# Kernel optimization log

Measured on AMD Instinct MI355X. Metric: run time of the kernel, lower is better.

The kernel has to match this reference:

```python
"""One layer of a bidirectional hybrid encoder trunk (Hymba-style parallel head groups).

Inputs:
  x   (BATCH, SEQ, D_MODEL) float32 residual stream; tokens lie on a grid of GRID_W columns
  mem (BATCH, N_MEM, D_MODEL) float32 fixed memory tokens, shared by every layer
  per-layer parameters stacked on a leading DEPTH axis
Output:
  (BATCH, SEQ, D_MODEL)

Per layer:
  h = RMSNorm(x); one combined projection h @ w_in whose columns are split into three head groups:
    A) 2-D neighbourhood attention (8 heads x 128): each query attends to the clamped
       min(8,ROWS) x 16 grid window, keys/values gathered per 128-query block, learned
       per-head 2-D relative position bias
    B) bidirectional S5 diagonal SSM: 32 channel groups of 16, each driving one 64-dim
       complex-diagonal MIMO state, ZOH discretisation, associative scan forward and
       backward (separate parameters), Re(C h) summed over directions + D*u, then GELU + GLU
    C) cross-attention (4 heads x 128) into the 256 memory tokens
  each group output RMS-normalised, concatenated, one output projection, post-RMSNorm, residual add;
  then sandwich-normalised squared-ReLU MLP (hidden 4*D_MODEL).
"""
import math
import jax, jax.numpy as jnp
from jax import lax

D_MODEL = 2048
BATCH = 1
SEQ = 16384
DEPTH = 1

GRID_W = 64
WIN_H = 8
WIN_W = 16
Q_BLOCK = 128
HEAD_DIM = 128
NA_WIDTH = D_MODEL // 2
NA_HEADS = NA_WIDTH // HEAD_DIM
SSM_WIDTH = D_MODEL // 4
SSM_CH = 16
SSM_GROUPS = SSM_WIDTH // SSM_CH
SSM_STATE = 64
MEM_WIDTH = D_MODEL // 4
MEM_HEADS = 4
MEM_HEAD_DIM = MEM_WIDTH // MEM_HEADS
N_MEM = 256
MIX_WIDTH = NA_WIDTH + SSM_WIDTH + MEM_WIDTH
IN_WIDTH = 3 * NA_WIDTH + SSM_WIDTH + MEM_WIDTH
D_FF = 4 * D_MODEL
EPS = 1e-6
DT_MIN = 1e-3
DT_MAX = 1e-1
LAM_RE_MAX = -1e-4


def rmsnorm(x, g):
    xf = x.astype(jnp.float32)
    y = xf * lax.rsqrt(jnp.mean(xf * xf, axis=-1, keepdims=True) + EPS)
    return (y * g.astype(jnp.float32)).astype(x.dtype)


def neighbourhood_tables(S):
    """Key indices (S, kh*kw) of each query's clamped grid window and flat bias offsets."""
    rows = S // GRID_W
    kh = min(WIN_H, rows)
    kw = min(WIN_W, GRID_W)
    t = jnp.arange(S, dtype=jnp.int32)
    r = t // GRID_W
    c = t % GRID_W
    rs = jnp.clip(r - kh // 2, 0, rows - kh)
    cs = jnp.clip(c - kw // 2, 0, GRID_W - kw)
    kr = rs[:, None, None] + jnp.arange(kh, dtype=jnp.int32)[None, :, None]
    kc = cs[:, None, None] + jnp.arange(kw, dtype=jnp.int32)[None, None, :]
    nbr = (kr * GRID_W + kc).reshape(S, kh * kw)
    off = ((kr - r[:, None, None] + WIN_H - 1) * (2 * WIN_W - 1)
           + (kc - c[:, None, None] + WIN_W - 1)).reshape(S, kh * kw)
    return nbr, off


def neighbourhood_attention(q, k, v, rpb):
    B, S, H, Dh = q.shape
    nbr, off = neighbourhood_tables(S)
    nk = nbr.shape[1]
    nb = S // Q_BLOCK
    rpb_flat = rpb.reshape(H, -1).astype(jnp.float32)
    scale = Dh ** -0.5
    qb = q.reshape(B, nb, Q_BLOCK, H, Dh).transpose(1, 0, 2, 3, 4)

    def block(args):
        q_blk, idx, bidx = args
        k_g = k[:, idx]
        v_g = v[:, idx]
        s = jnp.einsum('bqhd,bqkhd->bhqk', q_blk, k_g,
                       preferred_element_type=jnp.float32) * scale + rpb_flat[:, bidx][None]
        p = jax.nn.softmax(s, axis=-1).astype(v.dtype)
        return jnp.einsum('bhqk,bqkhd->bqhd', p, v_g)

    out = lax.map(block, (qb, nbr.reshape(nb, Q_BLOCK, nk), off.reshape(nb, Q_BLOCK, nk)))
    return out.transpose(1, 0, 2, 3, 4).reshape(B, S, H * Dh)


def s5_direction(u, lam_re, lam_im, log_dt, b_re, b_im, c_re, c_im, reverse):
    lam = lax.complex(jnp.minimum(lam_re.astype(jnp.float32), LAM_RE_MAX),
                      lam_im.astype(jnp.float32))
    dt = jnp.exp(log_dt.astype(jnp.float32))[:, None]
    lam_bar = jnp.exp(lam * dt)
    b = lax.complex(b_re.astype(jnp.float32), b_im.astype(jnp.float32))
    b_bar = ((lam_bar - 1.0) / lam)[..., None] * b
    bu = jnp.einsum('bsgc,gpc->bsgp', u.astype(jnp.complex64), b_bar)
    a = jnp.broadcast_to(lam_bar, bu.shape)

    def combine(e1, e2):
        a1, x1 = e1
        a2, x2 = e2
        return a1 * a2, a2 * x1 + x2

    _, h = lax.associative_scan(combine, (a, bu), axis=1, reverse=reverse)
    c = lax.complex(c_re.astype(jnp.float32), c_im.astype(jnp.float32))
    return jnp.einsum('bsgp,gcp->bsgc', h, c).real


def s5_mixer(u_flat, lam_re, lam_im, log_dt, b_re, b_im, c_re, c_im, d, w_glu, b_glu):
    B, S, _ = u_flat.shape
    u = u_flat.reshape(B, S, SSM_GROUPS, SSM_CH).astype(jnp.float32)
    y_f = s5_direction(u, lam_re[0], lam_im[0], log_dt[0], b_re[0], b_im[0], c_re[0], c_im[0], False)
    y_b = s5_direction(u, lam_re[1], lam_im[1], log_dt[1], b_re[1], b_im[1], c_re[1], c_im[1], True)
    y = (y_f + y_b + d.astype(jnp.float32) * u).reshape(B, S, SSM_WIDTH)
    y = jax.nn.gelu(y)
    y = y * jax.nn.sigmoid(y @ w_glu.astype(jnp.float32) + b_glu.astype(jnp.float32))
    return y.astype(u_flat.dtype)


def memory_cross_attention(q_flat, mem, mem_norm, w_mem_kv):
    B, S, _ = q_flat.shape
    q = q_flat.reshape(B, S, MEM_HEADS, MEM_HEAD_DIM)
    kv = rmsnorm(mem, mem_norm) @ w_mem_kv
    M = kv.shape[1]
    k, v = jnp.split(kv, 2, axis=-1)
    k = k.reshape(B, M, MEM_HEADS, MEM_HEAD_DIM)
    v = v.reshape(B, M, MEM_HEADS, MEM_HEAD_DIM)
    s = jnp.einsum('bshd,bmhd->bhsm', q, k, preferred_element_type=jnp.float32) * MEM_HEAD_DIM ** -0.5
    p = jax.nn.softmax(s, axis=-1).astype(v.dtype)
    return jnp.einsum('bhsm,bmhd->bshd', p, v).reshape(B, S, MEM_WIDTH)


def setup_inputs(seed: int = 0) -> dict:
    key = jax.random.key(seed)
    ks = jax.random.split(key, 32)
    L = DEPTH
    f32 = jnp.float32

    def dense(k, shape, fan_in):
        return jax.random.normal(k, shape, f32) * fan_in ** -0.5

    def gain(k, shape):
        return 1.0 + 0.02 * jax.random.normal(k, shape, f32)

    n = jnp.arange(SSM_STATE, dtype=f32)
    G, P, Cg = SSM_GROUPS, SSM_STATE, SSM_CH
    return {
        "x": jax.random.normal(ks[0], (BATCH, SEQ, D_MODEL), f32),
        "mem": jax.random.normal(ks[1], (BATCH, N_MEM, D_MODEL), f32),
        "norm_mix_pre": gain(ks[2], (L, D_MODEL)),
        "w_in": dense(ks[3], (L, D_MODEL, IN_WIDTH), D_MODEL),
        "na_rpb": 0.02 * jax.random.normal(ks[4], (L, NA_HEADS, 2 * WIN_H - 1, 2 * WIN_W - 1), f32),
        "ssm_lam_re": -0.5 + 0.01 * jax.random.normal(ks[5], (L, 2, G, P), f32),
        "ssm_lam_im": math.pi * n + 0.01 * jax.random.normal(ks[6], (L, 2, G, P), f32),
        "ssm_log_dt": jax.random.uniform(ks[7], (L, 2, G), f32, math.log(DT_MIN), math.log(DT_MAX)),
        "ssm_b_re": dense(ks[8], (L, 2, G, P, Cg), 2 * Cg),
        "ssm_b_im": dense(ks[9], (L, 2, G, P, Cg), 2 * Cg),
        "ssm_c_re": dense(ks[10], (L, 2, G, Cg, P), 2 * P),
        "ssm_c_im": dense(ks[11], (L, 2, G, Cg, P), 2 * P),
        "ssm_d": jax.random.normal(ks[12], (L, G, Cg), f32),
        "w_glu": dense(ks[13], (L, SSM_WIDTH, SSM_WIDTH), SSM_WIDTH),
        "b_glu": 0.01 * jax.random.normal(ks[14], (L, SSM_WIDTH), f32),
        "mem_norm": gain(ks[15], (L, D_MODEL)),
        "w_mem_kv": dense(ks[16], (L, D_MODEL, 2 * MEM_WIDTH), D_MODEL),
        "out_norm_na": gain(ks[17], (L, NA_WIDTH)),
        "out_norm_ssm": gain(ks[18], (L, SSM_WIDTH)),
        "out_norm_mem": gain(ks[19], (L, MEM_WIDTH)),
        "w_out": dense(ks[20], (L, MIX_WIDTH, D_MODEL), MIX_WIDTH),
        "norm_mix_post": gain(ks[21], (L, D_MODEL)),
        "norm_mlp_pre": gain(ks[22], (L, D_MODEL)),
        "w_ff1": dense(ks[23], (L, D_MODEL, D_FF), D_MODEL),
        "w_ff2": dense(ks[24], (L, D_FF, D_MODEL), D_FF),
        "norm_mlp_post": gain(ks[25], (L, D_MODEL)),
    }


def reference(x, mem, norm_mix_pre, w_in, na_rpb, ssm_lam_re, ssm_lam_im, ssm_log_dt,
              ssm_b_re, ssm_b_im, ssm_c_re, ssm_c_im, ssm_d, w_glu, b_glu, mem_norm,
              w_mem_kv, out_norm_na, out_norm_ssm, out_norm_mem, w_out, norm_mix_post,
              norm_mlp_pre, w_ff1, w_ff2, norm_mlp_post):
    B, S, _ = x.shape
    for l in range(DEPTH):
        h = rmsnorm(x, norm_mix_pre[l])
        proj = h @ w_in[l]
        q_na, k_na, v_na, u_ssm, q_mem = jnp.split(
            proj, [NA_WIDTH, 2 * NA_WIDTH, 3 * NA_WIDTH, 3 * NA_WIDTH + SSM_WIDTH], axis=-1)
        hs = (B, S, NA_HEADS, HEAD_DIM)
        y_na = neighbourhood_attention(q_na.reshape(hs), k_na.reshape(hs), v_na.reshape(hs), na_rpb[l])
        y_ssm = s5_mixer(u_ssm, ssm_lam_re[l], ssm_lam_im[l], ssm_log_dt[l], ssm_b_re[l], ssm_b_im[l],
                         ssm_c_re[l], ssm_c_im[l], ssm_d[l], w_glu[l], b_glu[l])
        y_mem = memory_cross_attention(q_mem, mem, mem_norm[l], w_mem_kv[l])
        y = jnp.concatenate([rmsnorm(y_na, out_norm_na[l]),
                             rmsnorm(y_ssm, out_norm_ssm[l]),
                             rmsnorm(y_mem, out_norm_mem[l])], axis=-1)
        x = x + rmsnorm(y @ w_out[l], norm_mix_post[l])
        h = rmsnorm(x, norm_mlp_pre[l])
        f = jnp.square(jax.nn.relu(h @ w_ff1[l])) @ w_ff2[l]
        x = x + rmsnorm(f, norm_mlp_post[l])
    return x
```

## Files before the change

### kernel.hip

```cpp
#include <hip/hip_runtime.h>
#include <cstdio>
#include <cstdint>
#ifndef PROBE_NA_REP
#define PROBE_NA_REP 1
#endif
#ifndef PROBE_MEM_REP
#define PROBE_MEM_REP 1
#endif
#ifndef PROBE_SCAN_REP
#define PROBE_SCAN_REP 1
#endif
#ifndef STAGGER_US
#define STAGGER_US 0
#endif
#ifndef PROBE_XBAR
#define PROBE_XBAR 0
#endif

namespace pg8 {
#define PG8_LAS __attribute__((address_space(3)))
typedef unsigned short bf16_t;
typedef short bf16x8 __attribute__((ext_vector_type(8)));
typedef float f32x4 __attribute__((ext_vector_type(4)));
typedef unsigned u32x4 __attribute__((ext_vector_type(4)));
constexpr int BM = 256, BK = 64, HALF = 128, HTB = HALF * BK * 2  , STAGE_BYTES = 8 * HTB, NXCD = 8, WGM = 8;

__host__ __device__ __forceinline__ int lds_byte(int r, int c) { const int st = (r >> 4) * 2 + (c >> 5), rr = r & 15, cc = c & 31, ob = rr * 64 + cc * 2; return st * 1024 + (ob ^ (((ob >> 9) & 1) << 5)); }
__host__ __device__ __forceinline__ void stage_rc(int b, int& R, int& C) { const int st = b / 1024, sb = b % 1024, swz = sb ^ (((sb >> 9) & 1) << 5); R = (st >> 1) * 16 + swz / 64; C = (st & 1) * 32 + (swz % 64) / 2; }
__host__ __device__ __forceinline__ int perm32(int rho) { const int n = rho >> 4, i = rho & 15; return 8 * (i >> 2) + 4 * n + (i & 3); }

struct Unit { int pm, pn, om, on; };
struct Gemm { const bf16_t* A; const bf16_t* Bt; int K, lda, ldb; };

struct StaticOrder {
    int nM, nN, nwg, G, c;
    __host__ __device__ void init(int M, int N, int G_, int c_) { nM = M / BM; nN = N / BM; nwg = nM * nN; G = G_; c = c_; }
    __host__ __device__ bool next(int i, Unit& u) const {
        const long L = (long)i * G + c; if (L >= nwg) return false;
        int wgid = (int)L; { const int q = nwg / NXCD, r = nwg % NXCD, xcd = wgid % NXCD, off = wgid / NXCD; wgid = (xcd < r ? xcd * (q + 1) : r * (q + 1) + (xcd - r) * q) + off; }
        const int nig = WGM * nN, gid = wgid / nig, fm = gid * WGM, gsz = (nM - fm) < WGM ? (nM - fm) : WGM;
        u.pm = fm + ((wgid % nig) % gsz); u.pn = (wgid % nig) / gsz; u.om = u.pm; u.on = u.pn; return true;
    }
    __device__ __forceinline__ void a_ready(const Unit&) const {}
    __device__ __forceinline__ void done(const Unit&) const {}
};
struct BatchOrder {
    int nb, njb, G, c;
    __host__ __device__ void init(int nb_, int njb_, int G_, int c_) { nb = nb_; njb = njb_; G = G_; c = c_; }
    __host__ __device__ bool next(int i, Unit& u) const {
        const long L = (long)i * G + c; if (L >= (long)nb * njb) return false;
        const int b = (int)L / njb, j = (int)L % njb; u.pm = b; u.pn = b * njb + j; u.om = b; u.on = j; return true;
    }
    __device__ __forceinline__ void a_ready(const Unit&) const {}
    __device__ __forceinline__ void done(const Unit&) const {}
};

struct PanelOrder {
    int nM, nN, nwg, G, c;
    __host__ __device__ void init(int M, int N, int G_, int c_) { nM = M / BM; nN = N / BM; nwg = nM * nN; G = G_; c = c_; }
    __host__ __device__ bool next(int i, Unit& u) const {
        const long L = (long)i * G + c; if (L >= nwg) return false;
        int wgid = (int)L; { const int q = nwg / NXCD, r = nwg % NXCD, xcd = wgid % NXCD, off = wgid / NXCD; wgid = (xcd < r ? xcd * (q + 1) : r * (q + 1) + (xcd - r) * q) + off; }
        const int nig = WGM * nN, gid = wgid / nig, fm = gid * WGM, w = wgid % nig;
        u.pm = fm + w / nN; u.pn = w % nN; u.om = u.pm; u.on = u.pn; return true;
    }
// ... 98 lines not shown
            __builtin_amdgcn_fence(__ATOMIC_ACQUIRE, "agent"); }
        asm volatile("s_waitcnt vmcnt(0) lgkmcnt(0)" ::: "memory"); __builtin_amdgcn_s_barrier(); asm volatile("" ::: "memory");
        if (lane < 32) { const unsigned* slot = xs + (size_t)(u.pm * BM + row) * 8; float tot = 0.f;
#pragma unroll
            for (int t = 0; t < 8; ++t) tot += __uint_as_float(__hip_atomic_load(slot + t, __ATOMIC_RELAXED, __HIP_MEMORY_SCOPE_AGENT));
            S[row] = 1.0f / sqrtf(tot * (1.0f / 2048.0f) + 1e-6f); }
        asm volatile("s_waitcnt lgkmcnt(0)" ::: "memory"); __builtin_amdgcn_s_barrier(); asm volatile("" ::: "memory");
        const size_t colg = (size_t)u.pn * BM + 4 * lane;
        const f32x4 ga = *(const f32x4*)(g1 + colg), gb = *(const f32x4*)(g2 + colg);
#pragma unroll 8
        for (int i = 0; i < 32; ++i) { const int r = wid * 32 + i; const size_t off = (size_t)(u.pm * BM + r) * 2048 + colg;
            const f32x4 xv = *(const f32x4*)(x + off); const unsigned long long ow = *(const unsigned long long*)(o + off);
            const unsigned long long fw = *(const PG8_LAS unsigned long long*)(lds + r * 512 + ((lane ^ (r & 15)) << 3));
            const float rsf = S[r], r1 = rs1[(size_t)(u.pm * BM + r)];
            const f32x4 ov = (f32x4){__uint_as_float((unsigned)ow << 16), __uint_as_float((unsigned)ow & 0xffff0000u), __uint_as_float((unsigned)(ow >> 32) << 16), __uint_as_float((unsigned)(ow >> 32) & 0xffff0000u)};
            const f32x4 fv = (f32x4){__uint_as_float((unsigned)fw << 16), __uint_as_float((unsigned)fw & 0xffff0000u), __uint_as_float((unsigned)(fw >> 32) << 16), __uint_as_float((unsigned)(fw >> 32) & 0xffff0000u)};
            *(f32x4*)(out + off) = xv + ov * r1 * ga + fv * rsf * gb; }
        asm volatile("s_waitcnt lgkmcnt(0)" ::: "memory"); __builtin_amdgcn_s_barrier(); asm volatile("" ::: "memory");
    }
};
struct EpiOutProj {
    static constexpr bool PERM = true, AFTER_DRAIN = false, KSCALE = true;
    bf16_t* O; int ldc; const float* rt;
    __device__ __forceinline__ void operator()(const f32x4 (&acc)[2][2][4][2], const Unit& u, int wr, int wc, int fr, int fq) const {
        const int row0 = u.om * BM + wr * 64 + fr, col0 = u.on * BM + wc * 32 + 8 * fq;
#pragma unroll
        for (int ai = 0; ai < 2; ++ai)
#pragma unroll
            for (int m = 0; m < 4; ++m) { bf16_t* rowp = O + (size_t)(row0 + ai * HALF + m * 16) * ldc + col0;
#pragma unroll
                for (int bj = 0; bj < 2; ++bj) store16_wt(rowp + bj * HALF, pack8(acc[ai][bj][m][0], acc[ai][bj][m][1])); }
    }
};
__device__ __forceinline__ float gelu_tanh(float x) {
    const float z = 0.7978845608028654f * (x + 0.044715f * x * x * x);
    return x * __builtin_amdgcn_rcpf(1.0f + __builtin_amdgcn_exp2f(-2.0f * 1.4426950408889634f * z));
}
struct EpiSsmD {
    static constexpr bool PERM = true, AFTER_DRAIN = false, KSCALE = false;
    bf16_t* Yg;
    __device__ __forceinline__ void operator()(const f32x4 (&acc)[2][2][4][2], const Unit& u, int wr, int wc, int fr, int fq) const {
        const int g = u.om, n0 = wr * 64 + fr, col0 = u.on * BM + wc * 32 + 8 * fq;
#pragma unroll
        for (int ai = 0; ai < 2; ++ai)
#pragma unroll
            for (int m = 0; m < 4; ++m) { const int n = n0 + ai * HALF + m * 16;
#pragma unroll
                for (int bj = 0; bj < 2; ++bj) { const int col = col0 + bj * HALF, t = col >> 4, c = col & 15; f32x4 v0 = acc[ai][bj][m][0], v1 = acc[ai][bj][m][1];
#pragma unroll
                    for (int j = 0; j < 4; ++j) { v0[j] = gelu_tanh(v0[j]); v1[j] = gelu_tanh(v1[j]); }
                    *(u32x4*)(Yg + (size_t)(n * 64 + t) * 512 + g * 16 + c) = pack8(v0, v1); } }
    }
};
struct EpiGlu {
    static constexpr bool PERM = true, AFTER_DRAIN = false, KSCALE = false;
    const bf16_t* Yg; const float* bglu; bf16_t* Y;
    __device__ __forceinline__ void operator()(const f32x4 (&acc)[2][2][4][2], const Unit& u, int wr, int wc, int fr, int fq) const {
        const int row0 = u.om * BM + wr * 64 + fr, col0 = u.on * BM + wc * 32 + 8 * fq;
#pragma unroll
        for (int ai = 0; ai < 2; ++ai)
#pragma unroll
            for (int m = 0; m < 4; ++m) { const int row = row0 + ai * HALF + m * 16;
#pragma unroll
                for (int bj = 0; bj < 2; ++bj) { const int col = col0 + bj * HALF;
                    const u32x4 yv = *(const u32x4*)(Yg + (size_t)row * 512 + col);
                    const f32x4 b0 = *(const f32x4*)(bglu + col), b1 = *(const f32x4*)(bglu + col + 4);
                    f32x4 v0 = acc[ai][bj][m][0] + b0, v1 = acc[ai][bj][m][1] + b1;
                    float y[8]; y[0] = __uint_as_float(yv.x << 16); y[1] = __uint_as_float(yv.x & 0xffff0000u); y[2] = __uint_as_float(yv.y << 16); y[3] = __uint_as_float(yv.y & 0xffff0000u);
                    y[4] = __uint_as_float(yv.z << 16); y[5] = __uint_as_float(yv.z & 0xffff0000u); y[6] = __uint_as_float(yv.w << 16); y[7] = __uint_as_float(yv.w & 0xffff0000u);
#pragma unroll
                    for (int j = 0; j < 4; ++j) { v0[j] = y[j] * __builtin_amdgcn_rcpf(1.0f + __builtin_amdgcn_exp2f(-1.4426950408889634f * v0[j]));
                                                  v1[j] = y[4 + j] * __builtin_amdgcn_rcpf(1.0f + __builtin_amdgcn_exp2f(-1.4426950408889634f * v1[j])); }
                    *(u32x4*)(Y + (size_t)row * 2048 + 1024 + col) = pack8(v0, v1); } }
    }
};

template <class Epi, class Sched, bool ALIGN_EPI = false, bool SP2 = false>
__device__ __forceinline__ void gemm_phase(PG8_LAS unsigned char* lds, const Gemm g, const Sched& S, const Epi& E) {
    int tid_ = threadIdx.x; asm volatile("" : "+v"(tid_));
    const int tid = tid_, wid = __builtin_amdgcn_readfirstlane(tid >> 6), lane = tid & 63, wr = wid >> 2, wc = wid & 3, fr = lane & 15, fq = lane >> 4;
    const int K = g.K, nt = K / BK;
    unsigned voffA[2], voffB[2];
#pragma unroll
    for (int i = 0; i < 2; ++i) { int R, C; stage_rc(tid * 16 + i * 8192, R, C); const int Rb = Epi::PERM ? ((R & ~31) + perm32(R & 31)) : R;
        voffA[i] = (unsigned)(R * g.lda + C) * 2u; voffB[i] = (unsigned)(Rb * g.ldb + C) * 2u; }
    const size_t kstep = (size_t)(BK * 2);
    const size_t hstepA = (size_t)HALF * g.lda * 2, hstepB = (size_t)HALF * g.ldb * 2;
    const size_t tstepA = 2 * hstepA, tstepB = 2 * hstepB;
    const unsigned ldsw = (unsigned)wid * 1024u;
    const int aoff = lds_byte(wr * 64 + fr, fq * 8), boff = lds_byte(wc * 32 + fr, fq * 8);
#define PG8_SA(b, h) (((b) * 2 + (h)) * HTB)
#define PG8_SB(b, h) ((4 + (b) * 2 + (h)) * HTB)
#define PG8_STAGE(bufoff, gbase, voff) do { _Pragma("unroll") for (int _i = 0; _i < 2; ++_i) \
        __builtin_amdgcn_global_load_lds((const unsigned*)((const char*)(gbase) + (voff)[_i]), (PG8_LAS unsigned*)(lds + (bufoff) + ldsw + _i * 8192), 16, 0, 0); } while (0)
#define PG8_LDA(dst, b, h) do { _Pragma("unroll") for (int m = 0; m < 4; ++m) _Pragma("unroll") for (int k = 0; k < 2; ++k) dst[m][k] = *(const PG8_LAS bf16x8*)(lds + PG8_SA(b, h) + aoff + m * 2048 + k * 1024); } while (0)
#define PG8_LDB(dst, b, h) do { _Pragma("unroll") for (int n = 0; n < 2; ++n) _Pragma("unroll") for (int k = 0; k < 2; ++k) dst[n][k] = *(const PG8_LAS bf16x8*)(lds + PG8_SB(b, h) + boff + n * 2048 + k * 1024); } while (0)
#define PG8_MMA(ai, bj, At, Bt) do { __builtin_amdgcn_s_setprio(1); _Pragma("unroll") for (int m = 0; m < 4; ++m) _Pragma("unroll") for (int n = 0; n < 2; ++n) _Pragma("unroll") for (int k = 0; k < 2; ++k) \
        acc[ai][bj][m][n] = __builtin_amdgcn_mfma_f32_16x16x32_bf16(Bt[n][k], At[m][k], acc[ai][bj][m][n], 0, 0, 0); __builtin_amdgcn_s_setprio(0); } while (0)
#define PG8_WAIT_V(n) asm volatile("s_waitcnt vmcnt(" #n ")" ::: "memory")
#define PG8_WAIT_L(n) asm volatile("s_waitcnt lgkmcnt(" #n ")" ::: "memory")
#define PG8_BAR __builtin_amdgcn_s_barrier()
#define PG8_SCHED __builtin_amdgcn_sched_barrier(0)
    Unit cur, nxt; int ui = 0;
    if (!S.next(0, cur)) return;
    if constexpr (Epi::KSCALE) {
        PG8_LAS float* xt = (PG8_LAS float*)(lds + STAGE_BYTES);
        xt[tid] = E.rt[(size_t)cur.pm * 512 + tid];
        Unit u1; if (S.next(1, u1)) xt[512 + tid] = E.rt[(size_t)u1.pm * 512 + tid];
    }
    f32x4 acc[2][2][4][2];
#pragma unroll
    for (int a = 0; a < 2; ++a)
#pragma unroll
        for (int b = 0; b < 2; ++b)
#pragma unroll
            for (int m = 0; m < 4; ++m)
#pragma unroll
                for (int n = 0; n < 2; ++n) acc[a][b][m][n] = (f32x4){0.f, 0.f, 0.f, 0.f};
    bf16x8 At[4][2], B0[2][2], B1[2][2];
    const char* cA = (const char*)g.A + (size_t)cur.pm * tstepA; const char* cB = (const char*)g.Bt + (size_t)cur.pn * tstepB;
    S.a_ready(cur);
    if constexpr (SP2) {
        PG8_STAGE(PG8_SB(0, 0), cB, voffB); PG8_STAGE(PG8_SB(0, 1), cB + hstepB, voffB); PG8_STAGE(PG8_SA(0, 0), cA, voffA); PG8_STAGE(PG8_SA(0, 1), cA + hstepA, voffA);
        if (wr == 1) PG8_BAR;
        PG8_WAIT_V(2); PG8_BAR;
        PG8_STAGE(PG8_SB(1, 0), cB + kstep, voffB); PG8_STAGE(PG8_SA(1, 0), cA + kstep, voffA); PG8_STAGE(PG8_SB(1, 1), cB + hstepB + kstep, voffB);
        PG8_WAIT_V(6); PG8_BAR;
    } else {
        PG8_STAGE(PG8_SB(0, 0), cB, voffB); PG8_STAGE(PG8_SA(0, 0), cA, voffA); PG8_STAGE(PG8_SB(0, 1), cB + hstepB, voffB); PG8_STAGE(PG8_SA(0, 1), cA + hstepA, voffA);
        if (wr == 1) PG8_BAR;
        PG8_WAIT_V(4); PG8_BAR;
        PG8_STAGE(PG8_SB(1, 0), cB + kstep, voffB); PG8_STAGE(PG8_SA(1, 0), cA + kstep, voffA); PG8_STAGE(PG8_SB(1, 1), cB + hstepB + kstep, voffB);
        PG8_WAIT_V(6); PG8_BAR;
    }
    for (;;) {
        const bool has_next = S.next(ui + 1, nxt);
        const char* nA = has_next ? (const char*)g.A + (size_t)nxt.pm * tstepA : cA; const char* nB = has_next ? (const char*)g.Bt + (size_t)nxt.pn * tstepB : cB;
        for (int t = 0; t < nt; t += 2) {
            if constexpr (Epi::KSCALE) { if (t == 16 || t == 24) {
                const PG8_LAS float* xt = (const PG8_LAS float*)(lds + STAGE_BYTES) + (ui & 1) * 512 + (t == 24 ? 1 : 0) + (wr * 64 + fr) * 2;
#pragma unroll
                for (int ai = 0; ai < 2; ++ai)
#pragma unroll
                    for (int m = 0; m < 4; ++m) { const float f = xt[(ai * HALF + m * 16) * 2];
#pragma unroll
                        for (int bj = 0; bj < 2; ++bj)
#pragma unroll
                            for (int n = 0; n < 2; ++n) acc[ai][bj][m][n] *= f; } } }
            const bool last = (t == nt - 2);
            const char* a1 = cA + (size_t)(t + 1) * kstep;
            const char* a2 = last ? nA : cA + (size_t)(t + 2) * kstep; const char* b2 = last ? nB : cB + (size_t)(t + 2) * kstep;
            const char* a3 = a2 + kstep; const char* b3 = b2 + kstep;
            if (last && has_next) S.a_ready(nxt);
            if constexpr (SP2) {
            PG8_LDB(B0, 0, 0); PG8_LDB(B1, 0, 1); PG8_SCHED; PG8_LDA(At, 0, 0); PG8_STAGE(PG8_SA(1, 1), a1 + hstepA, voffA);
            PG8_WAIT_V(8); PG8_WAIT_L(0); PG8_BAR; PG8_MMA(0, 0, At, B0); PG8_MMA(0, 1, At, B1); PG8_BAR; PG8_SCHED;
            PG8_LDA(At, 0, 1); PG8_STAGE(PG8_SB(0, 0), b2, voffB); PG8_STAGE(PG8_SB(0, 1), b2 + hstepB, voffB); PG8_STAGE(PG8_SA(0, 0), a2, voffA);
            PG8_WAIT_V(8); PG8_WAIT_L(0); PG8_BAR; PG8_MMA(1, 0, At, B0); PG8_MMA(1, 1, At, B1); PG8_BAR; PG8_SCHED;
            PG8_LDB(B0, 1, 0); PG8_LDB(B1, 1, 1); PG8_SCHED; PG8_LDA(At, 1, 0); PG8_STAGE(PG8_SA(0, 1), a2 + hstepA, voffA);
            PG8_WAIT_V(8); PG8_WAIT_L(0); PG8_BAR; PG8_MMA(0, 0, At, B0); PG8_MMA(0, 1, At, B1); PG8_BAR; PG8_SCHED;
            PG8_LDA(At, 1, 1); PG8_STAGE(PG8_SB(1, 0), b3, voffB); PG8_STAGE(PG8_SB(1, 1), b3 + hstepB, voffB); PG8_STAGE(PG8_SA(1, 0), a3, voffA);
            PG8_WAIT_V(8); PG8_WAIT_L(0); PG8_BAR; PG8_MMA(1, 0, At, B0); PG8_MMA(1, 1, At, B1); PG8_BAR; PG8_SCHED;
            } else {
            PG8_LDB(B0, 0, 0); PG8_SCHED; PG8_LDA(At, 0, 0); PG8_STAGE(PG8_SA(1, 1), a1 + hstepA, voffA);
            PG8_WAIT_L(8); PG8_BAR; PG8_WAIT_L(0); PG8_MMA(0, 0, At, B0); PG8_BAR; PG8_SCHED;
            PG8_LDB(B1, 0, 1); PG8_STAGE(PG8_SB(0, 0), b2, voffB);
            PG8_BAR; PG8_WAIT_L(0); PG8_MMA(0, 1, At, B1); PG8_BAR;
            PG8_LDA(At, 0, 1); PG8_STAGE(PG8_SA(0, 0), a2, voffA);
            PG8_BAR; PG8_WAIT_L(0); PG8_MMA(1, 0, At, B0); PG8_BAR; PG8_SCHED;
            PG8_STAGE(PG8_SB(0, 1), b2 + hstepB, voffB);
            PG8_WAIT_V(6); PG8_BAR; PG8_MMA(1, 1, At, B1); PG8_BAR;
            PG8_LDB(B0, 1, 0); PG8_SCHED; PG8_LDA(At, 1, 0); PG8_STAGE(PG8_SA(0, 1), a2 + hstepA, voffA);
            PG8_WAIT_L(8); PG8_BAR; PG8_WAIT_L(0); PG8_MMA(0, 0, At, B0); PG8_BAR; PG8_SCHED;
            PG8_LDB(B1, 1, 1); PG8_STAGE(PG8_SB(1, 0), b3, voffB);
            PG8_BAR; PG8_WAIT_L(0); PG8_MMA(0, 1, At, B1); PG8_BAR;
            PG8_LDA(At, 1, 1); PG8_STAGE(PG8_SA(1, 0), a3, voffA);
            PG8_BAR; PG8_WAIT_L(0); PG8_MMA(1, 0, At, B0); PG8_BAR; PG8_SCHED;
            PG8_STAGE(PG8_SB(1, 1), b3 + hstepB, voffB);
            PG8_WAIT_V(6); PG8_BAR; PG8_MMA(1, 1, At, B1); PG8_BAR;
            }
        }
        if constexpr (ALIGN_EPI) { if (wr == 0) PG8_BAR; }
        if constexpr (!Epi::AFTER_DRAIN) { E(acc, cur, wr, wc, fr, fq); S.done(cur); if constexpr (Epi::KSCALE) { Unit u2; if (S.next(ui + 2, u2)) ((PG8_LAS float*)(lds + STAGE_BYTES))[(ui & 1) * 512 + tid] = E.rt[(size_t)u2.pm * 512 + tid]; } }
        if (!has_next) break;
#pragma unroll
// ... 505 lines not shown
            const f32x2 w = PW[p * 65 + (dir == 0 ? 63 - s : s)]; float re[8], im[8];
#pragma unroll
            for (int j = 0; j < 8; ++j) { const f32x2 b = BB[p * 16 + hc * 8 + j]; re[j] = w.x * b.x - w.y * b.y; im[j] = w.x * b.y + w.y * b.x; }
            v4u o; o.x = pk2(re[0], re[1]); o.y = pk2(re[2], re[3]); o.z = pk2(re[4], re[5]); o.w = pk2(re[6], re[7]);
            *(GAS v4u*)(Pm + (size_t)(dir * 128 + p) * 1024 + s * 16 + hc * 8) = o;
            o.x = pk2(im[0], im[1]); o.y = pk2(im[2], im[3]); o.z = pk2(im[4], im[5]); o.w = pk2(im[6], im[7]);
            *(GAS v4u*)(Pm + (size_t)(dir * 128 + 64 + p) * 1024 + s * 16 + hc * 8) = o; }
        for (int it = tid; it < 512 * 8; it += 512) { const int oc = it & 7, rl = it >> 3, t = rl >> 3, c = 8 * ch + (rl & 7), row = t * 16 + c; float re[8], im[8];
#pragma unroll
            for (int j = 0; j < 8; ++j) { const int p = oc * 8 + j; const f32x2 w = PW[p * 65 + (dir == 0 ? t + 1 : 64 - t)], cc = CC[c * 64 + p]; re[j] = cc.x * w.x - cc.y * w.y; im[j] = -(cc.x * w.y + cc.y * w.x); }
            v4u o; o.x = pk2(re[0], re[1]); o.y = pk2(re[2], re[3]); o.z = pk2(re[4], re[5]); o.w = pk2(re[6], re[7]);
            *(GAS v4u*)(BtD + (size_t)row * UPITCH + 1024 + dir * 128 + oc * 8) = o;
            o.x = pk2(im[0], im[1]); o.y = pk2(im[2], im[3]); o.z = pk2(im[4], im[5]); o.w = pk2(im[6], im[7]);
            *(GAS v4u*)(BtD + (size_t)row * UPITCH + 1024 + dir * 128 + 64 + oc * 8) = o; }
        __syncthreads();
    }
    if (quarter == 0) KM[63 * 128 + pairl] = (bf16)f2bf(k0sum + (kc == kcp ? dd[g * 16 + kc] : 0.f));
    __syncthreads();
    for (int it = tid; it < 512 * 128; it += 512) { const int q = it & 127, rl = it >> 7, t = rl >> 3, cl = rl & 7, s = q >> 1, hc = q & 1;
        const v4u o = *(const LAS v4u*)(KM + (size_t)(t - s + 63) * 128 + cl * 16 + hc * 8);
        *(GAS v4u*)(BtD + (size_t)(t * 16 + 8 * ch + cl) * UPITCH + s * 16 + hc * 8) = o; }
    __syncthreads();
}
__device__ __forceinline__ unsigned wq_issue(Frame& F, gu32* head, int chunk) { return F.tid == 0 ? __hip_atomic_fetch_add(head, (unsigned)chunk, RLX_AGENT) : 0u; }
__device__ __forceinline__ int wq_take(Frame& F, unsigned ticket) {
    __syncthreads();
    if (F.tid == 0) F.MISC[4] = ticket;
    __syncthreads();
    return (int)F.MISC[4];
}
__device__ __forceinline__ void grp_sync(Frame& F, gu32* cnt, unsigned target) {
    VM_WAIT(); __syncthreads();
    if (F.tid == 0) { __hip_atomic_fetch_add(cnt, 1u, RLX_AGENT); unsigned sp = 0;
        while (__hip_atomic_load(cnt, RLX_AGENT) < target) { __builtin_amdgcn_s_sleep(1); if (++sp > (1u << 22)) break; }
        __builtin_amdgcn_fence(__ATOMIC_ACQUIRE, "agent"); VM_WAIT(); }
    __syncthreads();
}
__device__ __forceinline__ int wg_dequeue(Frame& F, gu32* head, int chunk) {
    __syncthreads();
    if (F.tid == 0) F.MISC[4] = __hip_atomic_fetch_add(head, (unsigned)chunk, RLX_AGENT);
    __syncthreads();
    return (int)F.MISC[4];
}
constexpr int KV_WG0 = 64;
constexpr int KV_ITEMS = (DM / 64) * (1024 / 32) + NMEM;
__device__ __forceinline__ void p0_prologue(Frame& F, int rep) {
    LAS float* scr = (LAS float*)(F.lds + RING_OFF + F.wave * 16384);
    if (blockIdx.x < 2 * NGRP) p0_ssm_group(F, blockIdx.x >> 1, blockIdx.x & 1);
    else if (blockIdx.x < KV_WG0 + 4) {
        const int j = blockIdx.x - KV_WG0;
        if (F.tid == 0) { unsigned sp = 0; while (__hip_atomic_load(F.ctl + CW_KVD, RLX_AGENT) < (unsigned)KV_ITEMS) { __builtin_amdgcn_s_sleep(8); if (++sp > (1u << 22)) break; }
            __builtin_amdgcn_fence(__ATOMIC_ACQUIRE, "agent"); VM_WAIT(); }
        __syncthreads();
        pg8::Gemm g{(const pg8::bf16_t*)(F.ws + WS_MEMN), (const pg8::bf16_t*)(F.ws + WS_WKV), DM, DM, DM}; pg8::OneUnit S; S.u = pg8::Unit{0, j, 0, j};
        pg8::EpiBf16<0> E{(pg8::bf16_t*)(F.ws + WS_KVM), 1024};
        pg8::gemm_phase<pg8::EpiBf16<0>, pg8::OneUnit, true, true>(F.lds + RING_OFF, g, S, E);
    }
    constexpr int I_KV = (DM / 64) * (1024 / 32), I_IN = (DM / 64) * (INW / 32), I_OUT = (DM / 64) * (DM / 32), I_F1 = (DM / 64) * (DFF / 32), I_F2 = (DFF / 64) * (DM / 32), I_GLU = (512 / 64) * (512 / 32);
    constexpr int NTR = KV_ITEMS + I_IN + I_OUT + I_F1 + I_F2 + I_GLU, NITEMS = NTR + SEQ, CHUNK = 8;
    static_assert(KV_ITEMS % CHUNK == 0, "KV items fill whole chunks");
    for (unsigned tk = wq_issue(F, F.ctl + CW_Q0, CHUNK);;) {
        const int base = wq_take(F, tk); if (base >= NITEMS) break; tk = wq_issue(F, F.ctl + CW_Q0, CHUNK);
        for (int it = base + F.wave; it < base + CHUNK && it < NITEMS; it += NWAVES) {
            int r = it;
            if (r >= NTR) { const int m = r - NTR; rms_row_to_bf16(F.lane, F.in[0] + (size_t)m * DM, (bf16*)(F.ws + WS_XN) + (size_t)m * DM); continue; }
            if (r < I_KV) { p0_transpose_item(F.in[16], DM, 1024, (bf16*)(F.ws + WS_WKV), F.in[15], scr, r, F.lane); continue; } r -= I_KV;
            if (r < NMEM) { rms_row_to_bf16(F.lane, F.in[1] + (size_t)r * DM, (bf16*)(F.ws + WS_MEMN) + (size_t)r * DM); continue; } r -= NMEM;
            if (r < I_IN) { p0_transpose_item(F.in[3], DM, INW, (bf16*)(F.ws + WS_WIN), F.in[2], scr, r, F.lane); continue; } r -= I_IN;
            if (r < I_OUT) { const int kb = r / (DM / 32), k0 = kb * 64;
                const float* gain = k0 < 1024 ? F.in[17] : (k0 < 1536 ? F.in[18] - 1024 : F.in[19] - 1536);
                p0_transpose_item(F.in[20], DM, DM, (bf16*)(F.ws + WS_WOUT), gain, scr, r, F.lane, 1); continue; } r -= I_OUT;
            if (r < I_F1) { p0_transpose_item(F.in[23], DM, DFF, (bf16*)(F.ws + WS_WFF1), F.in[22], scr, r, F.lane); continue; } r -= I_F1;
            if (r < I_F2) { p0_transpose_item(F.in[24], DFF, DM, (bf16*)(F.ws + WS_W2T), nullptr, scr, r, F.lane); continue; } r -= I_F2;
            p0_transpose_item(F.in[13], 512, 512, (bf16*)(F.ws + WS_WGLU), nullptr, scr, r, F.lane);
        }
        if (base < KV_ITEMS) {
            VM_WAIT(); __syncthreads();
            if (F.tid == 0) { __builtin_amdgcn_fence(__ATOMIC_RELEASE, "agent"); VM_WAIT(); __hip_atomic_fetch_add(F.ctl + CW_KVD, (unsigned)CHUNK, RLX_AGENT); }
        }
    }
}
template <bool NA>
__device__ __forceinline__ void naive_attn_task(Frame& F, int token, int h) {
    constexpr int NKL = NA ? 2 : 4;
    const int lane = F.lane;
    const bf16* Qn = (const bf16*)(F.ws + WS_QN); const bf16* Kn = (const bf16*)(F.ws + WS_KN); const bf16* Vn = (const bf16*)(F.ws + WS_VN);
    const bf16* Qm = (const bf16*)(F.ws + WS_QM); const bf16* KV = (const bf16*)(F.ws + WS_KVM); bf16* Y = (bf16*)(F.ws + WS_Y);
// ... 152 lines not shown
    __syncthreads();
#pragma unroll
    for (int m = 0; m < 4; ++m) { const int row = m * 16 + fr; const LAS f32x4* pp = (const LAS f32x4*)(part + row * 8); const f32x4 p0 = pp[0], p1 = pp[1];
        const float tot = ((p0.x + p0.y) + (p0.z + p0.w)) + ((p1.x + p1.y) + (p1.z + p1.w)); const float rs = 1.f / sqrtf(tot * (1.f / 512.f) + EPS);
#pragma unroll
        for (int n = 0; n < 4; ++n) { const int col = 64 * w + n * 16 + 4 * fq; const f32x4 v = acc[m][n] * rs;
            __hip_atomic_store((unsigned long long*)(Y + (size_t)row * 2048 + 1536 + col), (unsigned long long)pk2(v.x, v.y) | ((unsigned long long)pk2(v.z, v.w) << 32), RLX_AGENT); } }
    __syncthreads();
}

struct Args { const float* in[26]; float* out; unsigned char* ws; int ph_lo, ph_hi; };
constexpr int N_PHASES = 4;
__global__ void __launch_bounds__(NWAVES * 64, 2) mega(Args args) {
    extern __shared__ __attribute__((aligned(16))) unsigned char lds[];
    Frame F;
    F.lds = (LAS unsigned char*)lds;
    F.MISC = (volatile LAS unsigned*)(F.lds + MISC_OFF);
    F.tid = threadIdx.x; F.lane = F.tid & 63; F.wave = __builtin_amdgcn_readfirstlane(F.tid >> 6);
    F.G = gridDim.x; { const int bx = blockIdx.x; F.vcu = (F.G % 8 == 0) ? (bx % 8) * (F.G / 8) + bx / 8 : bx; }
    F.in = args.in;
    F.out = args.out; F.ws = args.ws; F.ctl = (gu32*)(args.ws + WS_CTL);
    for (int u = F.tid; u < (LDS_BYTES - LDSCTL_OFF) / 4; u += NWAVES * 64) ((LAS unsigned*)(F.lds + LDSCTL_OFF))[u] = 0u;
    __syncthreads();
    XcdBarrier bar = xcd_barrier_post((unsigned*)(F.ctl + CW_BAR), F.MISC + 8);
    const int lo = args.ph_lo, hi = args.ph_hi;
#define IN(k) (lo <= (k) && (k) < hi)
#define SEAM(k) do { if (IN(k) && IN((k) + 1)) xcd_barrier(bar); } while (0)
    unsigned char* ws = F.ws;
    const int gw = F.vcu * NWAVES + F.wave, NGW = F.G * NWAVES;
    using namespace pg8;
    for (int xb = 0; xb < PROBE_XBAR; ++xb) xcd_barrier(bar);
    if (IN(0)) { p0_prologue(F, 0); } SEAM(0);
    if (IN(1)) {
        Gemm g{(const bf16_t*)(ws + WS_XN), (const bf16_t*)(ws + WS_WIN), DM, DM, DM}; StaticOrder S; S.init(SEQ, INW, F.G, (int)blockIdx.x);
        EpiInProj E{ws, WS_QN, WS_U, WS_QM};
        gemm_phase<EpiInProj, StaticOrder, true, true>(F.lds + RING_OFF, g, S, E);
    } SEAM(1);
    if (IN(2)) {
        if (blockIdx.x < NGRP) {
            Gemm g{(const bf16_t*)(ws + WS_U), (const bf16_t*)(ws + WS_PM), 1024, UPITCH, 1024}; OneUnit S; S.u = Unit{(int)blockIdx.x, (int)blockIdx.x, (int)blockIdx.x, 0};
            EpiF32 E{(float*)(ws + WS_SLOC), 256};
            gemm_phase<EpiF32, OneUnit, true, true>(F.lds + RING_OFF, g, S, E);
            for (int sr_ = 0; sr_ < PROBE_SCAN_REP; ++sr_) ssm_scan_group(F, blockIdx.x);
            VM_WAIT(); __syncthreads();
            if (F.tid == 0) { __builtin_amdgcn_fence(__ATOMIC_RELEASE, "agent"); VM_WAIT(); __hip_atomic_store(F.ctl + CW_RDY + 64 * blockIdx.x, 1u, RLX_AGENT); }
        }
        for (unsigned tk = wq_issue(F, F.ctl + CW_Q2, 1);;) { const int uu = wq_take(F, tk); if (uu >= 512 * PROBE_NA_REP) break; const int u = uu & 511;
            const int qb = u >> 3, h = u & 7, r0 = qb * 4, kt0 = min(max(r0 - 4, 0), 248), krh = min(max(r0 - 1, 0), 248) + 7; int nt = krh - kt0 + 1; nt += nt & 1;
            tk = att::na_unit((char*)lds, (const bf16*)(ws + WS_QN) + (size_t)qb * 256 * 1024 + h * 128, (const bf16*)(ws + WS_KN) + h * 128, (const bf16*)(ws + WS_VN) + h * 128,
                         (bf16*)(ws + WS_Y) + (size_t)qb * 256 * 2048 + h * 128, nt, kt0, krh, r0, F.in[4] + h * 465, (float*)(ws + WS_SSQ) + (size_t)qb * 256 * 8 + h, (unsigned*)(F.ctl + CW_Q2)); }
        for (;;) { const int uu = wg_dequeue(F, F.ctl + CW_Q2 + 128, 1); if (uu >= 128) break;
            const int g = uu >> 2, j = uu & 3;
            if (F.tid == 0) { unsigned sp = 0; while (__hip_atomic_load(F.ctl + CW_RDY + 64 * g, RLX_AGENT) == 0u) { __builtin_amdgcn_s_sleep(8); if (++sp > (1u << 22)) break; }
                __builtin_amdgcn_fence(__ATOMIC_ACQUIRE, "agent"); VM_WAIT(); }
            __syncthreads();
            Gemm gd{(const bf16_t*)(ws + WS_U), (const bf16_t*)(ws + WS_BTD), UPITCH, UPITCH, UPITCH}; OneUnit S; S.u = Unit{g, g * 4 + j, g, j};
            EpiSsmD E{(bf16_t*)(ws + WS_YG)};
            gemm_phase<EpiSsmD, OneUnit, true, true>(F.lds + RING_OFF, gd, S, E); }
        for (unsigned tk = wq_issue(F, F.ctl + CW_Q2 + 64, 1);;) { const int uu = wq_take(F, tk); if (uu >= 256 * PROBE_MEM_REP) break; const int v = uu & 255, qb = v >> 2, h = v & 3;
            tk = att::attn_unit<false, 512>((char*)lds, (const bf16*)(ws + WS_QM) + (size_t)qb * 256 * 512 + h * 128, (const bf16*)(ws + WS_KVM) + h * 128, (const bf16*)(ws + WS_KVM) + 512 + h * 128,
                                       (bf16*)(ws + WS_Y) + (size_t)qb * 256 * 2048 + 1024 + h * 128, 4, 0, 0, nullptr, (float*)(ws + WS_SSQ) + (size_t)SEQ * 8 + (size_t)qb * 256 * 4 + h, 4, (unsigned*)(F.ctl + CW_Q2 + 64)); }
    } SEAM(2);
    if (IN(3)) {
        const int c = (int)blockIdx.x, gidx = (c & 7) * 4 + (c >> 6), mem = (c >> 3) & 7, PA = 2 * gidx;
        gu32* gcnt = F.ctl + CW_GRP + 64 * gidx;
        glu_norm_unit(F, 8 * gidx + mem);
        grp_sync(F, gcnt, 8u);
        { Gemm g{(const bf16_t*)(ws + WS_Y), (const bf16_t*)(ws + WS_WOUT), DM, DM, DM}; TwoUnits S; S.u0 = Unit{PA, mem, PA, mem}; S.u1 = Unit{PA + 1, mem, PA + 1, mem};
          EpiOutProj E{(bf16_t*)(ws + WS_XN), DM, (const float*)(ws + WS_RT)};
          gemm_phase<EpiOutProj, TwoUnits, true, true>(F.lds + RING_OFF, g, S, E); }
        grp_sync(F, gcnt, 16u);
        for (int i = 0; i < 8; ++i) { const int m = PA * 256 + 64 * mem + 8 * F.wave + i;
            mid_row(F.lane, F.in[0] + (size_t)m * DM, (const bf16*)(ws + WS_XN) + (size_t)m * DM, F.in[21], (bf16*)(ws + WS_Y) + (size_t)m * DM, (float*)(ws + WS_RS1) + m); }
        grp_sync(F, gcnt, 24u);
        { Gemm g{(const bf16_t*)(ws + WS_Y), (const bf16_t*)(ws + WS_WFF1), DM, DM, DM}; GroupFf1Order S{PA, mem, 0, 8};
          EpiBf16<1> E{(bf16_t*)(ws + WS_HID), DFF};
          gemm_phase<EpiBf16<1>, GroupFf1Order, true, true>(F.lds + RING_OFF, g, S, E); }
        grp_sync(F, gcnt, 32u);
#pragma unroll 1
        for (int i = 0; i < 2; ++i) {
            Gemm g{(const bf16_t*)(ws + WS_HID), (const bf16_t*)(ws + WS_W2T), DFF, DFF, DFF}; OneUnit S; S.u = Unit{PA + i, mem, PA + i, mem};
            EpiFusedFinal E{F.in[0], (const bf16_t*)(ws + WS_XN), (const float*)(ws + WS_RS1), F.in[21], F.in[25], F.out, (unsigned*)(ws + WS_XS), (unsigned*)(F.ctl + CW_PAN)};
            gemm_phase<EpiFusedFinal, OneUnit, false, true>(F.lds + RING_OFF, g, S, E); }
    }
#undef IN
#undef SEAM
}

#ifndef PROBE_PREFIX
#define PROBE_PREFIX -1
#endif
#ifndef MK_N_LAUNCHES
#define MK_N_LAUNCHES 1
#endif
extern "C" void kernel_launch(void* const* d_in, const int* in_sizes, int n_in, void* d_out, int out_size, void* d_ws, size_t ws_size, hipStream_t stream) {
    static int grid = 0;
    if (grid == 0) {
        if (n_in != 26 || in_sizes[0] != SEQ * DM || out_size != SEQ * DM || ws_size < WS_END) { fprintf(stderr, "kernel_launch: unexpected shapes: n_in %d in0 %d out %d ws %zu\n", n_in, n_in > 0 ? in_sizes[0] : -1, out_size, ws_size); grid = -1; return; }
        int dev = 0, cus = 0;
        if (hipGetDevice(&dev) != hipSuccess || hipDeviceGetAttribute(&cus, hipDeviceAttributeMultiprocessorCount, dev) != hipSuccess) { grid = -1; return; }
        if (hipFuncSetAttribute((const void*)mega, hipFuncAttributeMaxDynamicSharedMemorySize, LDS_BYTES) != hipSuccess) { fprintf(stderr, "kernel_launch: hipFuncSetAttribute failed\n"); grid = -1; return; }
        grid = cus;
    }
    if (grid < 0) return;
    if (hipMemsetAsync((char*)d_ws + WS_CTL, 0, CTL_ZERO_BYTES, stream) != hipSuccess) return;
    Args a{};
    for (int i = 0; i < 26; ++i) a.in[i] = (const float*)d_in[i];
    a.out = (float*)d_out; a.ws = (unsigned char*)d_ws;
    if (PROBE_PREFIX >= 0) { a.ph_lo = 0; a.ph_hi = PROBE_PREFIX + 1; hipLaunchKernelGGL(mega, dim3(grid), dim3(NWAVES * 64), LDS_BYTES, stream, a); (void)hipMemsetAsync((char*)d_ws + WS_CTL, 0, CTL_ZERO_BYTES, stream); }
    if (MK_N_LAUNCHES == 1) { a.ph_lo = 0; a.ph_hi = N_PHASES; hipLaunchKernelGGL(mega, dim3(grid), dim3(NWAVES * 64), LDS_BYTES, stream, a); }
    else for (int p = 0; p < N_PHASES; ++p) { a.ph_lo = p; a.ph_hi = p + 1; hipLaunchKernelGGL(mega, dim3(grid), dim3(NWAVES * 64), LDS_BYTES, stream, a); }
}
```

Before: 1.461 ms.

## Store FF1 hidden activations in LDS-tile image layout for FF2 A loads

The FF1 epilogue now applies squared-ReLU and writes the hidden activations in a pre-swizzled, tile-contiguous image that matches the LDS staging layout of the GEMM. The FF2 GEMM reads A through a new a_img mode with contiguous per-thread offsets and adjusted k/half/tile strides. This makes the FF2 A-operand global loads fully contiguous and cuts address arithmetic, at the cost of a custom layout tied to the tile geometry. The group-sync spin loop also sleeps longer per poll, which lowers polling traffic but may add wake-up latency.

```diff
diff --git a/kernel.hip b/kernel.hip
--- a/kernel.hip
+++ b/kernel.hip
@@ -30,7 +30,7 @@
 __host__ __device__ __forceinline__ int perm32(int rho) { const int n = rho >> 4, i = rho & 15; return 8 * (i >> 2) + 4 * n + (i & 3); }
 
 struct Unit { int pm, pn, om, on; };
-struct Gemm { const bf16_t* A; const bf16_t* Bt; int K, lda, ldb; };
+struct Gemm { const bf16_t* A; const bf16_t* Bt; int K, lda, ldb; int a_img; };
 
 struct StaticOrder {
     int nM, nN, nwg, G, c;
@@ -195,6 +195,24 @@
                 for (int bj = 0; bj < 2; ++bj) store16_wt(rowp + bj * HALF, pack8(acc[ai][bj][m][0], acc[ai][bj][m][1])); }
     }
 };
+struct EpiHidden {
+    static constexpr bool PERM = true, AFTER_DRAIN = false, KSCALE = false;
+    unsigned char* H;
+    __device__ __forceinline__ void operator()(const f32x4 (&acc)[2][2][4][2], const Unit& u, int wr, int wc, int fr, int fq) const {
+        unsigned char* pan = H + (size_t)u.om * ((size_t)BM * 8192 * 2);
+        const int inrow = ((fr * 64 + fq * 16) ^ (((fr >> 3) & 1) << 5));
+#pragma unroll
+        for (int ai = 0; ai < 2; ++ai)
+#pragma unroll
+            for (int m = 0; m < 4; ++m)
+#pragma unroll
+                for (int bj = 0; bj < 2; ++bj) { f32x4 v0 = acc[ai][bj][m][0], v1 = acc[ai][bj][m][1];
+#pragma unroll
+                    for (int j = 0; j < 4; ++j) { const float a = fmaxf(v0[j], 0.f), b = fmaxf(v1[j], 0.f); v0[j] = a * a; v1[j] = b * b; }
+                    const int kt = u.on * 4 + 2 * bj + (wc >> 1), st = (4 * wr + m) * 2 + (wc & 1);
+                    store16_wt(pan + ((size_t)kt * 2 + ai) * HTB + st * 1024 + inrow, pack8(v0, v1)); }
+    }
+};
 __device__ __forceinline__ float gelu_tanh(float x) {
     const float z = 0.7978845608028654f * (x + 0.044715f * x * x * x);
     return x * __builtin_amdgcn_rcpf(1.0f + __builtin_amdgcn_exp2f(-2.0f * 1.4426950408889634f * z));
@@ -246,10 +264,11 @@
     unsigned voffA[2], voffB[2];
 #pragma unroll
     for (int i = 0; i < 2; ++i) { int R, C; stage_rc(tid * 16 + i * 8192, R, C); const int Rb = Epi::PERM ? ((R & ~31) + perm32(R & 31)) : R;
-        voffA[i] = (unsigned)(R * g.lda + C) * 2u; voffB[i] = (unsigned)(Rb * g.ldb + C) * 2u; }
+        voffA[i] = g.a_img ? (unsigned)(tid * 16 + i * 8192) : (unsigned)(R * g.lda + C) * 2u; voffB[i] = (unsigned)(Rb * g.ldb + C) * 2u; }
     const size_t kstep = (size_t)(BK * 2);
-    const size_t hstepA = (size_t)HALF * g.lda * 2, hstepB = (size_t)HALF * g.ldb * 2;
-    const size_t tstepA = 2 * hstepA, tstepB = 2 * hstepB;
+    const size_t kstepA = g.a_img ? (size_t)(2 * HTB) : kstep;
+    const size_t hstepA = g.a_img ? (size_t)HTB : (size_t)HALF * g.lda * 2, hstepB = (size_t)HALF * g.ldb * 2;
+    const size_t tstepA = g.a_img ? (size_t)BM * g.lda * 2 : 2 * hstepA, tstepB = 2 * hstepB;
     const unsigned ldsw = (unsigned)wid * 1024u;
     const int aoff = lds_byte(wr * 64 + fr, fq * 8), boff = lds_byte(wc * 32 + fr, fq * 8);
 #define PG8_SA(b, h) (((b) * 2 + (h)) * HTB)
@@ -287,13 +306,13 @@
         PG8_STAGE(PG8_SB(0, 0), cB, voffB); PG8_STAGE(PG8_SB(0, 1), cB + hstepB, voffB); PG8_STAGE(PG8_SA(0, 0), cA, voffA); PG8_STAGE(PG8_SA(0, 1), cA + hstepA, voffA);
         if (wr == 1) PG8_BAR;
         PG8_WAIT_V(2); PG8_BAR;
-        PG8_STAGE(PG8_SB(1, 0), cB + kstep, voffB); PG8_STAGE(PG8_SA(1, 0), cA + kstep, voffA); PG8_STAGE(PG8_SB(1, 1), cB + hstepB + kstep, voffB);
+        PG8_STAGE(PG8_SB(1, 0), cB + kstep, voffB); PG8_STAGE(PG8_SA(1, 0), cA + kstepA, voffA); PG8_STAGE(PG8_SB(1, 1), cB + hstepB + kstep, voffB);
         PG8_WAIT_V(6); PG8_BAR;
     } else {
         PG8_STAGE(PG8_SB(0, 0), cB, voffB); PG8_STAGE(PG8_SA(0, 0), cA, voffA); PG8_STAGE(PG8_SB(0, 1), cB + hstepB, voffB); PG8_STAGE(PG8_SA(0, 1), cA + hstepA, voffA);
         if (wr == 1) PG8_BAR;
         PG8_WAIT_V(4); PG8_BAR;
-        PG8_STAGE(PG8_SB(1, 0), cB + kstep, voffB); PG8_STAGE(PG8_SA(1, 0), cA + kstep, voffA); PG8_STAGE(PG8_SB(1, 1), cB + hstepB + kstep, voffB);
+        PG8_STAGE(PG8_SB(1, 0), cB + kstep, voffB); PG8_STAGE(PG8_SA(1, 0), cA + kstepA, voffA); PG8_STAGE(PG8_SB(1, 1), cB + hstepB + kstep, voffB);
         PG8_WAIT_V(6); PG8_BAR;
     }
     for (;;) {
@@ -311,9 +330,9 @@
 #pragma unroll
                             for (int n = 0; n < 2; ++n) acc[ai][bj][m][n] *= f; } } }
             const bool last = (t == nt - 2);
-            const char* a1 = cA + (size_t)(t + 1) * kstep;
-            const char* a2 = last ? nA : cA + (size_t)(t + 2) * kstep; const char* b2 = last ? nB : cB + (size_t)(t + 2) * kstep;
-            const char* a3 = a2 + kstep; const char* b3 = b2 + kstep;
+            const char* a1 = cA + (size_t)(t + 1) * kstepA;
+            const char* a2 = last ? nA : cA + (size_t)(t + 2) * kstepA; const char* b2 = last ? nB : cB + (size_t)(t + 2) * kstep;
+            const char* a3 = a2 + kstepA; const char* b3 = b2 + kstep;
             if (last && has_next) S.a_ready(nxt);
             if constexpr (SP2) {
             PG8_LDB(B0, 0, 0); PG8_LDB(B1, 0, 1); PG8_SCHED; PG8_LDA(At, 0, 0); PG8_STAGE(PG8_SA(1, 1), a1 + hstepA, voffA);
@@ -885,7 +904,7 @@
 __device__ __forceinline__ void grp_sync(Frame& F, gu32* cnt, unsigned target) {
     VM_WAIT(); __syncthreads();
     if (F.tid == 0) { __hip_atomic_fetch_add(cnt, 1u, RLX_AGENT); unsigned sp = 0;
-        while (__hip_atomic_load(cnt, RLX_AGENT) < target) { __builtin_amdgcn_s_sleep(1); if (++sp > (1u << 22)) break; }
+        while (__hip_atomic_load(cnt, RLX_AGENT) < target) { __builtin_amdgcn_s_sleep(4); if (++sp > (1u << 22)) break; }
         __builtin_amdgcn_fence(__ATOMIC_ACQUIRE, "agent"); VM_WAIT(); }
     __syncthreads();
 }
@@ -905,7 +924,7 @@
         if (F.tid == 0) { unsigned sp = 0; while (__hip_atomic_load(F.ctl + CW_KVD, RLX_AGENT) < (unsigned)KV_ITEMS) { __builtin_amdgcn_s_sleep(8); if (++sp > (1u << 22)) break; }
             __builtin_amdgcn_fence(__ATOMIC_ACQUIRE, "agent"); VM_WAIT(); }
         __syncthreads();
-        pg8::Gemm g{(const pg8::bf16_t*)(F.ws + WS_MEMN), (const pg8::bf16_t*)(F.ws + WS_WKV), DM, DM, DM}; pg8::OneUnit S; S.u = pg8::Unit{0, j, 0, j};
+        pg8::Gemm g{(const pg8::bf16_t*)(F.ws + WS_MEMN), (const pg8::bf16_t*)(F.ws + WS_WKV), DM, DM, DM, 0}; pg8::OneUnit S; S.u = pg8::Unit{0, j, 0, j};
         pg8::EpiBf16<0> E{(pg8::bf16_t*)(F.ws + WS_KVM), 1024};
         pg8::gemm_phase<pg8::EpiBf16<0>, pg8::OneUnit, true, true>(F.lds + RING_OFF, g, S, E);
     }
@@ -1124,13 +1143,13 @@
     for (int xb = 0; xb < PROBE_XBAR; ++xb) xcd_barrier(bar);
     if (IN(0)) { p0_prologue(F, 0); } SEAM(0);
     if (IN(1)) {
-        Gemm g{(const bf16_t*)(ws + WS_XN), (const bf16_t*)(ws + WS_WIN), DM, DM, DM}; StaticOrder S; S.init(SEQ, INW, F.G, (int)blockIdx.x);
+        Gemm g{(const bf16_t*)(ws + WS_XN), (const bf16_t*)(ws + WS_WIN), DM, DM, DM, 0}; StaticOrder S; S.init(SEQ, INW, F.G, (int)blockIdx.x);
         EpiInProj E{ws, WS_QN, WS_U, WS_QM};
         gemm_phase<EpiInProj, StaticOrder, true, true>(F.lds + RING_OFF, g, S, E);
     } SEAM(1);
     if (IN(2)) {
         if (blockIdx.x < NGRP) {
-            Gemm g{(const bf16_t*)(ws + WS_U), (const bf16_t*)(ws + WS_PM), 1024, UPITCH, 1024}; OneUnit S; S.u = Unit{(int)blockIdx.x, (int)blockIdx.x, (int)blockIdx.x, 0};
+            Gemm g{(const bf16_t*)(ws + WS_U), (const bf16_t*)(ws + WS_PM), 1024, UPITCH, 1024, 0}; OneUnit S; S.u = Unit{(int)blockIdx.x, (int)blockIdx.x, (int)blockIdx.x, 0};
             EpiF32 E{(float*)(ws + WS_SLOC), 256};
             gemm_phase<EpiF32, OneUnit, true, true>(F.lds + RING_OFF, g, S, E);
             for (int sr_ = 0; sr_ < PROBE_SCAN_REP; ++sr_) ssm_scan_group(F, blockIdx.x);
@@ -1146,7 +1165,7 @@
             if (F.tid == 0) { unsigned sp = 0; while (__hip_atomic_load(F.ctl + CW_RDY + 64 * g, RLX_AGENT) == 0u) { __builtin_amdgcn_s_sleep(8); if (++sp > (1u << 22)) break; }
                 __builtin_amdgcn_fence(__ATOMIC_ACQUIRE, "agent"); VM_WAIT(); }
             __syncthreads();
-            Gemm gd{(const bf16_t*)(ws + WS_U), (const bf16_t*)(ws + WS_BTD), UPITCH, UPITCH, UPITCH}; OneUnit S; S.u = Unit{g, g * 4 + j, g, j};
+            Gemm gd{(const bf16_t*)(ws + WS_U), (const bf16_t*)(ws + WS_BTD), UPITCH, UPITCH, UPITCH, 0}; OneUnit S; S.u = Unit{g, g * 4 + j, g, j};
             EpiSsmD E{(bf16_t*)(ws + WS_YG)};
             gemm_phase<EpiSsmD, OneUnit, true, true>(F.lds + RING_OFF, gd, S, E); }
         for (unsigned tk = wq_issue(F, F.ctl + CW_Q2 + 64, 1);;) { const int uu = wq_take(F, tk); if (uu >= 256 * PROBE_MEM_REP) break; const int v = uu & 255, qb = v >> 2, h = v & 3;
@@ -1158,20 +1177,20 @@
         gu32* gcnt = F.ctl + CW_GRP + 64 * gidx;
         glu_norm_unit(F, 8 * gidx + mem);
         grp_sync(F, gcnt, 8u);
-        { Gemm g{(const bf16_t*)(ws + WS_Y), (const bf16_t*)(ws + WS_WOUT), DM, DM, DM}; TwoUnits S; S.u0 = Unit{PA, mem, PA, mem}; S.u1 = Unit{PA + 1, mem, PA + 1, mem};
+        { Gemm g{(const bf16_t*)(ws + WS_Y), (const bf16_t*)(ws + WS_WOUT), DM, DM, DM, 0}; TwoUnits S; S.u0 = Unit{PA, mem, PA, mem}; S.u1 = Unit{PA + 1, mem, PA + 1, mem};
           EpiOutProj E{(bf16_t*)(ws + WS_XN), DM, (const float*)(ws + WS_RT)};
           gemm_phase<EpiOutProj, TwoUnits, true, true>(F.lds + RING_OFF, g, S, E); }
         grp_sync(F, gcnt, 16u);
         for (int i = 0; i < 8; ++i) { const int m = PA * 256 + 64 * mem + 8 * F.wave + i;
             mid_row(F.lane, F.in[0] + (size_t)m * DM, (const bf16*)(ws + WS_XN) + (size_t)m * DM, F.in[21], (bf16*)(ws + WS_Y) + (size_t)m * DM, (float*)(ws + WS_RS1) + m); }
         grp_sync(F, gcnt, 24u);
-        { Gemm g{(const bf16_t*)(ws + WS_Y), (const bf16_t*)(ws + WS_WFF1), DM, DM, DM}; GroupFf1Order S{PA, mem, 0, 8};
-          EpiBf16<1> E{(bf16_t*)(ws + WS_HID), DFF};
-          gemm_phase<EpiBf16<1>, GroupFf1Order, true, true>(F.lds + RING_OFF, g, S, E); }
+        { Gemm g{(const bf16_t*)(ws + WS_Y), (const bf16_t*)(ws + WS_WFF1), DM, DM, DM, 0}; GroupFf1Order S{PA, mem, 0, 8};
+          EpiHidden E{ws + WS_HID};
+          gemm_phase<EpiHidden, GroupFf1Order, true, true>(F.lds + RING_OFF, g, S, E); }
         grp_sync(F, gcnt, 32u);
 #pragma unroll 1
         for (int i = 0; i < 2; ++i) {
-            Gemm g{(const bf16_t*)(ws + WS_HID), (const bf16_t*)(ws + WS_W2T), DFF, DFF, DFF}; OneUnit S; S.u = Unit{PA + i, mem, PA + i, mem};
+            Gemm g{(const bf16_t*)(ws + WS_HID), (const bf16_t*)(ws + WS_W2T), DFF, DFF, DFF, 1}; OneUnit S; S.u = Unit{PA + i, mem, PA + i, mem};
             EpiFusedFinal E{F.in[0], (const bf16_t*)(ws + WS_XN), (const float*)(ws + WS_RS1), F.in[21], F.in[25], F.out, (unsigned*)(ws + WS_XS), (unsigned*)(F.ctl + CW_PAN)};
             gemm_phase<EpiFusedFinal, OneUnit, false, true>(F.lds + RING_OFF, g, S, E); }
     }
```

Measured after the change: 1.436 ms. Within noise of the previous version (-1.7%).
